# Kernel tuning notes

Hardware: AMD Instinct MI355X
Metric: run time of the kernel (lower is better)

Reference implementation:

```python
"""Hybrid streaming-encoder trunk: DEPTH layers of a Griffin-style gated parallel-branch block.

Each layer:
  h  = x + W_out( sigmoid(gA) * PoolMixer(u_pool) + sigmoid(gB) * DiffAttn(q, k, v) )
       where [u_pool | q | k | v | gA | gB] = RMSNorm(x) @ W_in  (one combined input projection)
  x' = h + SwiGLU(RMSNorm(h))
All token mixers are chunk-causal with CHUNK = 64 frames.

Inputs:  x (BATCH, SEQ, D_MODEL) float32 plus per-layer stacked parameters.
Output:  (BATCH, SEQ, D_MODEL).
"""
import math
import jax, jax.numpy as jnp
from jax import lax
import numpy as np

D_MODEL = 1024
BATCH = 1
SEQ = 16384
DEPTH = 4

CHUNK = 64
QBLK = 128
POOL_WIDTH = D_MODEL
POOL_GROUPS = 4
POOL_GROUP = POOL_WIDTH // POOL_GROUPS
POOL_WINDOWS = (2, 4, 8, 16)
DIFF_QK_DIM = 128
DIFF_V_DIM = 2 * DIFF_QK_DIM
DIFF_HEADS = D_MODEL // DIFF_V_DIM
DIFF_QK_WIDTH = DIFF_HEADS * 2 * DIFF_QK_DIM
DIFF_V_WIDTH = DIFF_HEADS * DIFF_V_DIM
ROT_DIM = DIFF_QK_DIM // 4
ROPE_THETA = 500000.0
N_BRANCHES = 2
IN_WIDTH = POOL_WIDTH + 2 * DIFF_QK_WIDTH + DIFF_V_WIDTH + N_BRANCHES * D_MODEL
FFN_HIDDEN = -(-8 * D_MODEL // (3 * 256)) * 256
NORM_EPS = 1e-6


def rmsnorm(x, g):
    xf = x.astype(jnp.float32)
    y = xf * lax.rsqrt(jnp.mean(xf * xf, axis=-1, keepdims=True) + NORM_EPS)
    return (y * g.astype(jnp.float32)).astype(x.dtype)


def rotary_tables(seq, dtype):
    pos = jnp.arange(seq, dtype=jnp.float32)
    inv_freq = ROPE_THETA ** (-jnp.arange(0, ROT_DIM, 2, dtype=jnp.float32) / ROT_DIM)
    ang = pos[:, None] * inv_freq[None, :]
    return jnp.cos(ang).astype(dtype), jnp.sin(ang).astype(dtype)


def apply_partial_rotary(t, cos, sin):
    half = ROT_DIM // 2
    t1, t2, rest = t[..., :half], t[..., half:ROT_DIM], t[..., ROT_DIM:]
    return jnp.concatenate([t1 * cos - t2 * sin, t2 * cos + t1 * sin, rest], axis=-1)


def pool_mixer(u, w_pool, scale):
    b, s, _ = u.shape
    ug = u.reshape(b, s, POOL_GROUPS, POOL_GROUP)
    t_idx = jnp.arange(s, dtype=jnp.float32)[None, :, None]
    outs = []
    for gi, w in enumerate(POOL_WINDOWS):
        xg = ug[:, :, gi, :].astype(jnp.float32)
        c = jnp.cumsum(xg, axis=1)
        c_shift = jnp.pad(c, ((0, 0), (w, 0), (0, 0)))[:, :s]
        count = jnp.minimum(t_idx + 1.0, float(w))
        outs.append((c - c_shift) / count - xg)
    pooled = jnp.stack(outs, axis=2).astype(u.dtype)
    y = jnp.einsum('bsgc,gcd->bsgd', pooled, w_pool)
    return y.reshape(b, s, POOL_WIDTH) * scale


def diff_attention(q, k, v, lam):
    b, h, _, s, d = q.shape
    nblk = s // QBLK
    chunk_ids = jnp.arange(s) // CHUNK
    qb = q.reshape(b, h, 2, nblk, QBLK, d).transpose(3, 0, 1, 2, 4, 5)
    qc = chunk_ids.reshape(nblk, QBLK)
    scale = DIFF_QK_DIM ** -0.5
    neg = jnp.finfo(jnp.float32).min

    def one_block(args):
        qi, ci = args
        sc = jnp.einsum('bhcqd,bhckd->bhcqk', qi, k).astype(jnp.float32) * scale
        mask = ci[:, None] >= chunk_ids[None, :]
        p = jax.nn.softmax(jnp.where(mask, sc, neg), axis=-1)
        a = p[:, :, 0] - lam * p[:, :, 1]
        return jnp.einsum('bhqk,bhkv->bhqv', a.astype(v.dtype), v)

    out = lax.map(one_block, (qb, qc))
    return out.transpose(1, 2, 0, 3, 4).reshape(b, h, s, DIFF_V_DIM)


def setup_inputs(seed: int = 0) -> dict:
    key = jax.random.key(seed)
    ks = jax.random.split(key, 16)
    f32 = jnp.float32
    nrm = lambda k, shp, std: jax.random.normal(k, shp, f32) * std
    return {
        "x": jax.random.normal(ks[0], (BATCH, SEQ, D_MODEL), f32),
        "norm1_g": 1.0 + nrm(ks[1], (DEPTH, D_MODEL), 0.02),
        "w_in": nrm(ks[2], (DEPTH, D_MODEL, IN_WIDTH), D_MODEL ** -0.5),
        "q_norm_g": 1.0 + nrm(ks[3], (DEPTH, DIFF_QK_DIM), 0.02),
        "k_norm_g": 1.0 + nrm(ks[4], (DEPTH, DIFF_QK_DIM), 0.02),
        "lam_q1": nrm(ks[5], (DEPTH, DIFF_QK_DIM), 0.1),
        "lam_k1": nrm(ks[6], (DEPTH, DIFF_QK_DIM), 0.1),
        "lam_q2": nrm(ks[7], (DEPTH, DIFF_QK_DIM), 0.1),
        "lam_k2": nrm(ks[8], (DEPTH, DIFF_QK_DIM), 0.1),
        "subln_g": 1.0 + nrm(ks[9], (DEPTH, DIFF_V_DIM), 0.02),
        "pool_w": nrm(ks[10], (DEPTH, POOL_GROUPS, POOL_GROUP, POOL_GROUP), POOL_GROUP ** -0.5),
        "pool_scale": 1.0 + nrm(ks[11], (DEPTH, POOL_WIDTH), 0.02),
        "w_out": nrm(ks[12], (DEPTH, D_MODEL, D_MODEL), D_MODEL ** -0.5),
        "norm2_g": 1.0 + nrm(ks[13], (DEPTH, D_MODEL), 0.02),
        "w_ffn_in": nrm(ks[14], (DEPTH, D_MODEL, 2 * FFN_HIDDEN), D_MODEL ** -0.5),
        "w_ffn_out": nrm(ks[15], (DEPTH, FFN_HIDDEN, D_MODEL), FFN_HIDDEN ** -0.5),
    }


def reference(x, norm1_g, w_in, q_norm_g, k_norm_g, lam_q1, lam_k1, lam_q2, lam_k2,
              subln_g, pool_w, pool_scale, w_out, norm2_g, w_ffn_in, w_ffn_out):
    b, s, _ = x.shape
    cos, sin = rotary_tables(s, x.dtype)
    splits = np.cumsum([POOL_WIDTH, DIFF_QK_WIDTH, DIFF_QK_WIDTH, DIFF_V_WIDTH, D_MODEL]).tolist()
    for i in range(DEPTH):
        lam_init = 0.8 - 0.6 * math.exp(-0.3 * i)
        xn = rmsnorm(x, norm1_g[i])
        proj = xn @ w_in[i]
        u_pool, q, k, v, g_a, g_b = jnp.split(proj, splits, axis=-1)
        q = q.reshape(b, s, DIFF_HEADS, 2, DIFF_QK_DIM).transpose(0, 2, 3, 1, 4)
        k = k.reshape(b, s, DIFF_HEADS, 2, DIFF_QK_DIM).transpose(0, 2, 3, 1, 4)
        q = apply_partial_rotary(rmsnorm(q, q_norm_g[i]), cos, sin)
        k = apply_partial_rotary(rmsnorm(k, k_norm_g[i]), cos, sin)
        v = v.reshape(b, s, DIFF_HEADS, DIFF_V_DIM).transpose(0, 2, 1, 3)
        lam = (jnp.exp(jnp.sum(lam_q1[i].astype(jnp.float32) * lam_k1[i].astype(jnp.float32)))
               - jnp.exp(jnp.sum(lam_q2[i].astype(jnp.float32) * lam_k2[i].astype(jnp.float32)))
               + lam_init)
        o = diff_attention(q, k, v, lam)
        o = rmsnorm(o, subln_g[i]) * (1.0 - lam_init)
        attn_out = o.transpose(0, 2, 1, 3).reshape(b, s, DIFF_V_WIDTH)
        pool_out = pool_mixer(u_pool, pool_w[i], pool_scale[i])
        merged = jax.nn.sigmoid(g_a) * pool_out + jax.nn.sigmoid(g_b) * attn_out
        x = x + merged @ w_out[i]
        hn = rmsnorm(x, norm2_g[i])
        gate, up = jnp.split(hn @ w_ffn_in[i], 2, axis=-1)
        x = x + (jax.nn.silu(gate) * up) @ w_ffn_out[i]
    return x
```

## Files before the change

kernel.hip:

```cpp
#include <hip/hip_runtime.h>
#include <hip/hip_cooperative_groups.h>
#include <cstdio>
#include <cstdint>
#include <cmath>
namespace cg = cooperative_groups;

#define LAS __attribute__((address_space(3)))
typedef unsigned short bf16_t;
typedef short bf16x8 __attribute__((ext_vector_type(8)));
typedef float f32x4 __attribute__((ext_vector_type(4)));
typedef float f32x16 __attribute__((ext_vector_type(16)));
typedef unsigned u32x4 __attribute__((ext_vector_type(4)));
typedef unsigned u32x2 __attribute__((ext_vector_type(2)));

constexpr int M = 16384, D = 1024, NIN = 6144, FF = 2816, NFF2 = 5632, DEPTH = 4;
constexpr float NORM_EPS = 1e-6f;
constexpr float QSC = 0.08838834764831845f * 1.4426950408889634f;
constexpr size_t ACT_ELEMS = (size_t)M * D;

constexpr size_t MiB = 1u << 20;
constexpr size_t SZ_WIN = (size_t)NIN * D * 2, SZ_WOUT = (size_t)D * D * 2, SZ_WFF = (size_t)NFF2 * D * 2, SZ_WFO = (size_t)D * FF * 2, SZ_POOL = 4 * 256 * 256 * 2;
constexpr size_t OFF_WIN = 0, OFF_WOUT = OFF_WIN + SZ_WIN, OFF_WFF = OFF_WOUT + SZ_WOUT, OFF_WFO = OFF_WFF + SZ_WFF, OFF_POOL = OFF_WFO + SZ_WFO, LAYER_W = OFF_POOL + SZ_POOL;
static_assert(LAYER_W == 31 * MiB, "weights per layer");
constexpr size_t WS_W = 0;
constexpr size_t WS_ACT = 124 * MiB;
constexpr size_t WS_ATTN = WS_ACT + 6 * 32 * MiB;
constexpr size_t WS_XB = WS_ATTN + 32 * MiB;
constexpr size_t WS_SSQ = WS_XB + 32 * MiB;
constexpr size_t WS_COS = WS_SSQ + 4 * M * 4;
constexpr size_t WS_SIN = WS_COS + (size_t)M * 16 * 4;
constexpr size_t WS_BAR = WS_SIN + (size_t)M * 16 * 4;
constexpr size_t WS_BAR_BYTES = 16384;
constexpr size_t WS_END = WS_BAR + WS_BAR_BYTES;
constexpr size_t WS_FFACT = WS_ACT;
constexpr size_t WS_MERGED = WS_ACT + 32 * MiB;
constexpr size_t WS_POOLED = WS_ACT + 64 * MiB;
static_assert((size_t)M * FF * 2 <= 96 * MiB, "ffn activation overlay");

constexpr int RING_BYTES = 131072, XL_OFF = RING_BYTES, XL_BYTES = 8192, LDS_BYTES = 147456;
constexpr int NWAVES = 8, NTHREADS = 512, GRID = 256;

__device__ __forceinline__ unsigned cvt_pk_bf16(float lo, float hi) { unsigned r; asm volatile("v_cvt_pk_bf16_f32 %0, %1, %2" : "=v"(r) : "v"(lo), "v"(hi)); return r; }
__device__ __forceinline__ float bf_lo(unsigned w) { return __uint_as_float(w << 16); }
__device__ __forceinline__ float bf_hi(unsigned w) { return __uint_as_float(w & 0xffff0000u); }
__device__ __forceinline__ u32x4 pack8(const f32x4 a, const f32x4 b) { u32x4 w; w.x = cvt_pk_bf16(a[0], a[1]); w.y = cvt_pk_bf16(a[2], a[3]); w.z = cvt_pk_bf16(b[0], b[1]); w.w = cvt_pk_bf16(b[2], b[3]); return w; }
__device__ __forceinline__ void unpack8(const u32x4 w, f32x4& a, f32x4& b) { a = (f32x4){bf_lo(w.x), bf_hi(w.x), bf_lo(w.y), bf_hi(w.y)}; b = (f32x4){bf_lo(w.z), bf_hi(w.z), bf_lo(w.w), bf_hi(w.w)}; }
__device__ __forceinline__ float sigmoidf_(float x) { return __builtin_amdgcn_rcpf(1.0f + __builtin_amdgcn_exp2f(-1.4426950408889634f * x)); }
__device__ __forceinline__ int lane_id() { int r; asm volatile("v_mbcnt_lo_u32_b32 %0, -1, 0\n\tv_mbcnt_hi_u32_b32 %0, -1, %0" : "=v"(r)); return r; }
#define XB_TMO      128
#define XB_XCNT(j)  (256  + 64 * (j))
#define XB_XSUB(j)  (1280 + 64 * (j))
#define XB_XGEN(j)  (2304 + 64 * (j))
#define XB_TOP      3328
#define XB_TOPGEN   3392
#define XCD_BAR_WORDS 3456
#define XB_SPIN_CAP (1u << 22)
__device__ __forceinline__ unsigned xb_ld(unsigned* p)              { return __hip_atomic_load(p, __ATOMIC_RELAXED, __HIP_MEMORY_SCOPE_AGENT); }
__device__ __forceinline__ unsigned xb_add(unsigned* p, unsigned v) { return __hip_atomic_fetch_add(p, v, __ATOMIC_RELAXED, __HIP_MEMORY_SCOPE_AGENT); }
__device__ __forceinline__ unsigned xb_xcc_id() { return (unsigned)__builtin_amdgcn_s_getreg((3 << 11) | 20) & 0xFu; }
#define XB_SPIN(cond, bar) do { unsigned _sp = 0; while (cond) { __builtin_amdgcn_s_sleep(1); \
    if ((++_sp & 255u) == 0u) { if (xb_ld(&(bar)[XB_TMO])) break; if (_sp > XB_SPIN_CAP) { atomicAdd(&(bar)[XB_TMO], 1u); break; } } } } while (0)
__device__ __forceinline__ void xcd_barrier_complete(unsigned* bar, unsigned x, unsigned& nloc, unsigned& nx) {
    const unsigned G = gridDim.x;
    unsigned sum, cnt, mine, sp = 0u;
    for (;;) {
        sum = 0u; cnt = 0u; mine = 0u;
#pragma unroll
        for (unsigned j = 0; j < 16; ++j) { const unsigned c = xb_ld(&bar[XB_XCNT(j)]); sum += c; cnt += (c > 0u) ? 1u : 0u; mine = (j == x) ? c : mine; }
        if (sum == G) break;
        __builtin_amdgcn_s_sleep(1);
        if ((++sp & 255u) == 0u) { if (xb_ld(&bar[XB_TMO])) break; if (sp > XB_SPIN_CAP) { atomicAdd(&bar[XB_TMO], 1u); break; } }
    }
    nloc = mine > 0u ? mine : 1u; nx = cnt > 0u ? cnt : 1u;
}
__device__ __forceinline__ void grid_barrier(unsigned* bar, volatile LAS unsigned* st, int wv) {
    asm volatile("s_waitcnt vmcnt(0) lgkmcnt(0)" ::: "memory");
    __syncthreads();
    if (wv == 0) {
        if (lane_id() == 0) {
            const unsigned x = xb_xcc_id();
            unsigned nloc = st[0], nx = st[1];
            if (nloc == 0u) { xcd_barrier_complete(bar, x, nloc, nx); st[0] = nloc; st[1] = nx; }
            const unsigned old = xb_add(&bar[XB_XSUB(x)], 1u);
            const unsigned gen = old / nloc;
            if (old + 1u == (gen + 1u) * nloc) {
                __builtin_amdgcn_fence(__ATOMIC_RELEASE, "agent");
                asm volatile("s_waitcnt vmcnt(0)" ::: "memory");
                const unsigned og = xb_add(&bar[XB_TOP], 1u);
                const unsigned tg = og / nx;
                if (og + 1u == (tg + 1u) * nx) xb_add(&bar[XB_TOPGEN], 1u);
                else XB_SPIN(xb_ld(&bar[XB_TOPGEN]) == tg, bar);
                __builtin_amdgcn_fence(__ATOMIC_ACQUIRE, "agent");
                xb_add(&bar[XB_XGEN(x)], 1u);
                asm volatile("s_waitcnt vmcnt(0)" ::: "memory");
            } else {
                XB_SPIN(xb_ld(&bar[XB_XGEN(x)]) == gen, bar);
                __builtin_amdgcn_fence(__ATOMIC_ACQUIRE, "agent");
                asm volatile("s_waitcnt vmcnt(0)" ::: "memory");
            }
        }
    }
    __syncthreads();
}
__device__ __forceinline__ float xor32_sum(float v) { auto rr = __builtin_amdgcn_permlane32_swap(__float_as_uint(v), __float_as_uint(v), false, false); return __uint_as_float(rr[0]) + __uint_as_float(rr[1]); }
__device__ __forceinline__ float xor32_get(float v, int hi) { auto rr = __builtin_amdgcn_permlane32_swap(__float_as_uint(v), __float_as_uint(v), false, false); return hi ? __uint_as_float(rr[0]) : __uint_as_float(rr[1]); }
__device__ __forceinline__ float xor16_sum(float v) { return v + __uint_as_float((unsigned)__builtin_amdgcn_ds_swizzle((int)__float_as_uint(v), 0x401F)); }
__device__ __forceinline__ float wave_sum_rl(float v) { float s = 0.f;
#pragma unroll
    for (int i = 0; i < 64; ++i) s += __uint_as_float((unsigned)__builtin_amdgcn_readlane((int)__float_as_uint(v), i));
    return s; }
__device__ __forceinline__ float wave_max_rl(float v) { float s = 0.f;
#pragma unroll
    for (int i = 0; i < 64; ++i) s = fmaxf(s, __uint_as_float((unsigned)__builtin_amdgcn_readlane((int)__float_as_uint(v), i)));
    return s; }
#define LDS_BAR() do { asm volatile("s_waitcnt lgkmcnt(0)" ::: "memory"); __builtin_amdgcn_s_barrier(); asm volatile("" ::: "memory"); } while (0)

namespace pg8 {
constexpr int BM = 256, BK = 64, HALF = 128, HTB = HALF * BK * 2, NXCD = 8, WGM = 8;
__device__ __forceinline__ int lds_byte(int r, int c) { const int st = (r >> 4) * 2 + (c >> 5), rr = r & 15, cc = c & 31, ob = rr * 64 + cc * 2; return st * 1024 + (ob ^ (((ob >> 9) & 1) << 5)); }
__device__ __forceinline__ void stage_rc(int b, int& R, int& C) { const int st = b / 1024, sb = b % 1024, swz = sb ^ (((sb >> 9) & 1) << 5); R = (st >> 1) * 16 + swz / 64; C = (st & 1) * 32 + (swz % 64) / 2; }
__device__ __forceinline__ int perm32(int rho) { const int n = rho >> 4, i = rho & 15; return 8 * (i >> 2) + 4 * n + (i & 3); }

// ... 395 lines not shown
                    const int ks = i - 8;
                    if (ks == 0) s1 = __builtin_amdgcn_mfma_f32_32x32x16_bf16(kf[i % 3], qr[0], f32x16{}, 0, 0, 0);
                    else s1 = __builtin_amdgcn_mfma_f32_32x32x16_bf16(kf[i % 3], qr[ks], s1, 0, 0, 0);
                    s0[2 * ks] = __builtin_amdgcn_exp2f(SHIFT ? s0[2 * ks] - cshift : s0[2 * ks]); s0[2 * ks + 1] = __builtin_amdgcn_exp2f(SHIFT ? s0[2 * ks + 1] - cshift : s0[2 * ks + 1]);
                    if (ks >= 1) { sa += s0[2 * ks - 2] + s0[2 * ks - 1]; pw[(ks - 1) >> 2][(ks - 1) & 3] = cvtpk_s(s0[2 * ks - 2], s0[2 * ks - 1]); }
                }
                ATT_SB();
            }
#pragma unroll
            for (int j = 0; j < 32; ++j) {
                if (j + 2 < 32) ATT_VFRAG(vf[(j + 2) % 3], j + 2);
                if ((j & 3) == 1 && j < 16) { if (has_next) { switch (4 + (j >> 2)) {
                    case 0: dma_piece<0>(kvo, vvo, kbn, vbn, kdn, vdn); break; case 1: dma_piece<1>(kvo, vvo, kbn, vbn, kdn, vdn); break;
                    case 2: dma_piece<2>(kvo, vvo, kbn, vbn, kdn, vdn); break; case 3: dma_piece<3>(kvo, vvo, kbn, vbn, kdn, vdn); break;
                    case 4: dma_piece<4>(kvo, vvo, kbn, vbn, kdn, vdn); break; case 5: dma_piece<5>(kvo, vvo, kbn, vbn, kdn, vdn); break;
                    case 6: dma_piece<6>(kvo, vvo, kbn, vbn, kdn, vdn); break; default: dma_piece<7>(kvo, vvo, kbn, vbn, kdn, vdn); break; } } }
                o[j & 7] = __builtin_amdgcn_mfma_f32_32x32x16_bf16(vf[j % 3], __builtin_bit_cast(bf16x8, pw[j >> 3]), o[j & 7], 0, 0, 0);
                if (j == 0) { sa += s0[14] + s0[15]; pw[1][3] = cvtpk_s(s0[14], s0[15]); }
                if (j < 16) s1[j] = __builtin_amdgcn_exp2f(SHIFT ? s1[j] - cshift : s1[j]);
                if (j >= 1 && j < 17) sb += s1[j - 1];
                if (j >= 2 && j < 18 && !(j & 1)) pw[2 + ((j - 2) >> 3)][((j - 2) & 7) >> 1] = cvtpk_s(s1[j - 2], s1[j - 1]);
                ATT_SB();
            }
            lsum += sa + sb;
#undef ATT_KFRAG
#undef ATT_VFRAG
        }
    }
#undef ATT_SB
    const float l = xor32_sum(lsum);
    const float inv = 1.0f / l;
    ATT_WAIT_BAR();
    LAS f32x4* X = (LAS f32x4*)shm;
    if (comp == 1) {
        const float sc = inv * lam;
#pragma unroll
        for (int d0 = 0; d0 < 8; ++d0)
#pragma unroll
            for (int r4 = 0; r4 < 4; ++r4)
                { X[(w * 32 + d0 * 4 + r4) * 64 + lane] = (f32x4){o[d0][4 * r4] * sc, o[d0][4 * r4 + 1] * sc, o[d0][4 * r4 + 2] * sc, o[d0][4 * r4 + 3] * sc}; __builtin_amdgcn_sched_barrier(0); }
    }
    ATT_WAIT_BAR();
    if (comp == 0) {
        float ss = 0.f;
#pragma unroll
        for (int d0 = 0; d0 < 8; ++d0)
#pragma unroll
            for (int r4 = 0; r4 < 4; ++r4) {
                const f32x4 x = X[(w * 32 + d0 * 4 + r4) * 64 + lane];
#pragma unroll
                for (int i = 0; i < 4; ++i) { const float dd = o[d0][4 * r4 + i] * inv - x[i]; o[d0][4 * r4 + i] = dd; ss += dd * dd; }
                if (r4 == 3) __builtin_amdgcn_sched_barrier(0);
            }
        ss = xor32_sum(ss);
        const float rstd = __builtin_amdgcn_rsqf(ss * (1.0f / 256.0f) + NORM_EPS) * osc;
        bf16_t* orow = O + (size_t)(q0 + 32 * w + r32) * D + h * 256 + 4 * hi;
#pragma unroll
        for (int d0 = 0; d0 < 8; ++d0)
#pragma unroll
            for (int r4 = 0; r4 < 4; ++r4) {
                const int dv = 32 * d0 + 8 * r4;
                const f32x4 g4 = *(const f32x4*)(subg + dv + 4 * hi);
                u32x2 wv; wv.x = cvt_pk_bf16(o[d0][4 * r4] * rstd * g4[0], o[d0][4 * r4 + 1] * rstd * g4[1]); wv.y = cvt_pk_bf16(o[d0][4 * r4 + 2] * rstd * g4[2], o[d0][4 * r4 + 3] * rstd * g4[3]);
                *(u32x2*)(orow + dv) = wv;
                if (r4 == 3) __builtin_amdgcn_sched_barrier(0);
            }
    }
    ATT_WAIT_BAR();
#undef ATT_DMA
}

template <int IDX> __device__ __forceinline__ void dma_piece2(unsigned kvo, unsigned vvo, const char* kbn, const char* vbn, unsigned kdn, unsigned vdn) {
    unsigned keep, tv;
    if constexpr (IDX < 2) {
        constexpr int dl = IDX * 16; const unsigned dst = kdn + IDX * 0x400;
        asm volatile("s_mov_b32 %0, m0\n\ts_mov_b32 m0, %3\n\tv_add_u32 %1, %4, %2\n\ts_nop 0\n\tglobal_load_lds_dwordx4 %1, %5\n\ts_mov_b32 m0, %0"
                     : "=&s"(keep), "=&v"(tv) : "v"(kvo), "s"(dst), "i"(dl), "s"(kbn) : "memory");
    } else {
        constexpr int dl = (IDX - 2) * 0x8000; const unsigned dst = vdn + (IDX - 2) * 0x400;
        asm volatile("s_mov_b32 %0, m0\n\ts_mov_b32 m0, %3\n\tv_add_u32 %1, %4, %2\n\ts_nop 0\n\tglobal_load_lds_dwordx4 %1, %5\n\ts_mov_b32 m0, %0"
                     : "=&s"(keep), "=&v"(tv) : "v"(vvo), "s"(dst), "i"(dl), "s"(vbn) : "memory");
    }
}
template <bool SHIFT> __device__ __forceinline__ void attn_item2(int h, int comp, int qb, const bf16_t* Q, const bf16_t* Kt, const bf16_t* V, bf16_t* O, char* shm, float oscale, float cshift, int wv) {
    constexpr int STG = 49152, VOFF = 16384;
    int tid_ = (wv << 6) | lane_id(); asm volatile("" : "+v"(tid_));
    const int tid = tid_, lane = tid & 63, r32 = lane & 31, hi = lane >> 5;
    const int wid = __builtin_amdgcn_readfirstlane(tid >> 6);
    const int q0 = qb * 256;
    const unsigned lds0 = (unsigned)(uintptr_t)shm;
    const lds_cptr shm3 = (lds_cptr)shm;
    const unsigned kvo = (unsigned)(lane * D + wid * 16) * 2u;
    const unsigned vvo = (unsigned)((lane >> 2) * D + wid * 32 + (lane & 3) * 8) * 2u;
    const char* kbase = (const char*)(Kt + h * 256 + comp * 128);
    const char* vbase = (const char*)(V + h * 256);
    const int NT = 4 * qb + 4, NTw = 4 * qb + 1 + (wid >> 1);
    {
        const unsigned kd0 = (unsigned)__builtin_amdgcn_readfirstlane(lds0 + wid * 2048), vd0 = (unsigned)__builtin_amdgcn_readfirstlane(lds0 + VOFF + wid * 4096);
        dma_piece2<0>(kvo, vvo, kbase, vbase, kd0, vd0); dma_piece2<1>(kvo, vvo, kbase, vbase, kd0, vd0); dma_piece2<2>(kvo, vvo, kbase, vbase, kd0, vd0);
        dma_piece2<3>(kvo, vvo, kbase, vbase, kd0, vd0); dma_piece2<4>(kvo, vvo, kbase, vbase, kd0, vd0); dma_piece2<5>(kvo, vvo, kbase, vbase, kd0, vd0);
    }
    bf16x8 qr[8];
    { const bf16_t* qp = Q + (size_t)(q0 + 32 * wid + r32) * D + h * 256 + comp * 128 + hi * 8;
#pragma unroll
      for (int ks = 0; ks < 8; ++ks) qr[ks] = *(const bf16x8*)(qp + ks * 16); }
    f32x16 o[8];
#pragma unroll
    for (int d0 = 0; d0 < 8; ++d0) o[d0] = f32x16{};
    float lsum = 0.f;
    const int koff = hi * 1024 + r32 * 16;
    const int voff = VOFF + ((r32 >> 4) & 1) * 32 + (r32 & 3) * 8 + (4 * hi + ((r32 & 15) >> 2)) * 64;
#define ATT_SB() __builtin_amdgcn_sched_barrier(0)
#define ATT_KFRAG(i_) (*(const LAS bf16x8*)(kb + ((i_) & 7) * 2048 + ((i_) >> 3) * 512))
#define ATT_VFRAG(dst, j_) do { const v4i16_t lo_ = vtr(vb + ((j_) & 7) * 4096 + ((j_) >> 3) * 1024), hh_ = vtr(vb + ((j_) & 7) * 4096 + ((j_) >> 3) * 1024 + 512); \
        dst = (bf16x8){lo_[0], lo_[1], lo_[2], lo_[3], hh_[0], hh_[1], hh_[2], hh_[3]}; } while (0)
#define ATT_P2(ix) dma_piece2<ix>(kvo, vvo, kbn, vbn, kdn, vdn)
    for (int t = 0; t < NT; ++t) {
        const int st = (t & 1) * STG;
        ATT_WAIT_BAR();
        const bool has_next = (t + 1 < NT);
        const char* kbn = kbase + (size_t)(t + 1) * (KV * D * 2); const char* vbn = vbase + (size_t)(t + 1) * (KV * D * 2);
        const unsigned kdn = (unsigned)__builtin_amdgcn_readfirstlane(lds0 + (STG - st) + wid * 2048), vdn = (unsigned)__builtin_amdgcn_readfirstlane(lds0 + (STG - st) + VOFF + wid * 4096);
        if (t >= NTw) { if (has_next) { ATT_P2(0); ATT_P2(1); ATT_P2(2); ATT_P2(3); ATT_P2(4); ATT_P2(5); } }
        if (t < NTw) {
            const lds_cptr kb = shm3 + st + koff;
            const lds_cptr vb = shm3 + st + voff;
            f32x16 s0, s1;
            u32x4 pw[4];
            bf16x8 kf[3], vf[3];
            float sa = 0.f, sb = 0.f;
            kf[0] = ATT_KFRAG(0); kf[1] = ATT_KFRAG(1);
#pragma unroll
            for (int i = 0; i < 16; ++i) {
                if (i + 2 < 16) kf[(i + 2) % 3] = ATT_KFRAG(i + 2);
                if (i == 4) { if (has_next) ATT_P2(0); }
                if (i == 12) { if (has_next) ATT_P2(1); }
                if (i == 14) ATT_VFRAG(vf[0], 0);
                if (i == 15) ATT_VFRAG(vf[1], 1);
                if (i < 8) {
                    if (i == 0) s0 = __builtin_amdgcn_mfma_f32_32x32x16_bf16(kf[0], qr[0], f32x16{}, 0, 0, 0);
                    else s0 = __builtin_amdgcn_mfma_f32_32x32x16_bf16(kf[i % 3], qr[i], s0, 0, 0, 0);
                } else {
                    const int ks = i - 8;
                    if (ks == 0) s1 = __builtin_amdgcn_mfma_f32_32x32x16_bf16(kf[i % 3], qr[0], f32x16{}, 0, 0, 0);
                    else s1 = __builtin_amdgcn_mfma_f32_32x32x16_bf16(kf[i % 3], qr[ks], s1, 0, 0, 0);
                    s0[2 * ks] = __builtin_amdgcn_exp2f(SHIFT ? s0[2 * ks] - cshift : s0[2 * ks]); s0[2 * ks + 1] = __builtin_amdgcn_exp2f(SHIFT ? s0[2 * ks + 1] - cshift : s0[2 * ks + 1]);
                    if (ks >= 1) { sa += s0[2 * ks - 2] + s0[2 * ks - 1]; pw[(ks - 1) >> 2][(ks - 1) & 3] = cvtpk_s(s0[2 * ks - 2], s0[2 * ks - 1]); }
                }
                ATT_SB();
            }
#pragma unroll
            for (int j = 0; j < 32; ++j) {
                if (j + 2 < 32) ATT_VFRAG(vf[(j + 2) % 3], j + 2);
                if (j == 1) { if (has_next) ATT_P2(2); }
                if (j == 5) { if (has_next) ATT_P2(3); }
                if (j == 9) { if (has_next) ATT_P2(4); }
                if (j == 13) { if (has_next) ATT_P2(5); }
                o[j & 7] = __builtin_amdgcn_mfma_f32_32x32x16_bf16(vf[j % 3], __builtin_bit_cast(bf16x8, pw[j >> 3]), o[j & 7], 0, 0, 0);
                if (j == 0) { sa += s0[14] + s0[15]; pw[1][3] = cvtpk_s(s0[14], s0[15]); }
                if (j < 16) s1[j] = __builtin_amdgcn_exp2f(SHIFT ? s1[j] - cshift : s1[j]);
                if (j >= 1 && j < 17) sb += s1[j - 1];
                if (j >= 2 && j < 18 && !(j & 1)) pw[2 + ((j - 2) >> 3)][((j - 2) & 7) >> 1] = cvtpk_s(s1[j - 2], s1[j - 1]);
                ATT_SB();
            }
            lsum += sa + sb;
        }
    }
#undef ATT_SB
#undef ATT_KFRAG
#undef ATT_VFRAG
#undef ATT_P2
    const float sc = oscale / xor32_sum(lsum);
    ATT_WAIT_BAR();
    LAS unsigned char* stg = (LAS unsigned char*)shm + wid * 16896;
#pragma unroll
    for (int d0 = 0; d0 < 8; ++d0)
#pragma unroll
        for (int r4 = 0; r4 < 4; ++r4) {
            const int dv = 32 * d0 + 8 * r4 + 4 * hi;
            u32x2 wv2; wv2.x = cvt_pk_bf16(o[d0][4 * r4] * sc, o[d0][4 * r4 + 1] * sc); wv2.y = cvt_pk_bf16(o[d0][4 * r4 + 2] * sc, o[d0][4 * r4 + 3] * sc);
            *(LAS u32x2*)(stg + r32 * 528 + dv * 2) = wv2;
            if (r4 == 3) __builtin_amdgcn_sched_barrier(0);
        }
    asm volatile("s_waitcnt lgkmcnt(0)" ::: "memory");
    bf16_t* obase = O + (size_t)(q0 + 32 * wid) * D + h * 256 + (lane & 31) * 8;
#pragma unroll
    for (int i = 0; i < 16; ++i) {
        const int row = 2 * i + (lane >> 5);
        const u32x4 v = *(const LAS u32x4*)(stg + row * 528 + (lane & 31) * 16);
        *(u32x4*)(obase + (size_t)row * D) = v;
    }
    ATT_WAIT_BAR();
}
}

struct Args { const float* in[16]; float* out; unsigned char* ws; float invf[16]; };

__device__ __forceinline__ float wave_sum(float v) {
#pragma unroll
    for (int o = 1; o < 64; o <<= 1) v += __shfl_xor(v, o);
    return v;
}
__device__ __forceinline__ float wave_max(float v) {
#pragma unroll
    for (int o = 1; o < 64; o <<= 1) v = fmaxf(v, __shfl_xor(v, o));
    return v;
}
__device__ __forceinline__ unsigned f2bf(float f) { unsigned u = __builtin_bit_cast(unsigned, f); return (u + 0x7fffu + ((u >> 16) & 1u)) >> 16; }
__device__ __forceinline__ unsigned pk2(float lo, float hi) { return f2bf(lo) | (f2bf(hi) << 16); }

__device__ __forceinline__ void p0_transpose_item(const float* W, int K, int N, bf16_t* WT, int dest_row0, const float* gk, LAS float* scr, int k0, int n0, int lane) {
    float wv_[32];
    const float* wp = W + (size_t)(k0 + (lane >> 5)) * N + n0 + (lane & 31);
#pragma unroll
    for (int i = 0; i < 32; ++i) wv_[i] = wp[(size_t)(2 * i) * N];
    if (gk) {
#pragma unroll
        for (int i = 0; i < 32; ++i) wv_[i] *= gk[k0 + 2 * i + (lane >> 5)];
    }
#pragma unroll
    for (int i = 0; i < 32; ++i) scr[(2 * i + (lane >> 5)) * 33 + (lane & 31)] = wv_[i];
    asm volatile("s_waitcnt lgkmcnt(0)" ::: "memory");
    const int c = lane & 7;
#pragma unroll
    for (int j = 0; j < 4; ++j) { const int n = (lane >> 3) + 8 * j; const LAS float* s = scr + (8 * c) * 33 + n;
        u32x4 o; o.x = cvt_pk_bf16(s[0 * 33], s[1 * 33]); o.y = cvt_pk_bf16(s[2 * 33], s[3 * 33]); o.z = cvt_pk_bf16(s[4 * 33], s[5 * 33]); o.w = cvt_pk_bf16(s[6 * 33], s[7 * 33]);
        *(u32x4*)(WT + (size_t)(dest_row0 + n) * K + k0 + 8 * c) = o; }
    asm volatile("s_waitcnt lgkmcnt(0)" ::: "memory");
}

__device__ __forceinline__ void sincos_d(float angf, float& sn, float& cs) {
    const double a = (double)angf;
    const double n = rint(a * 0.63661977236758134308);
    double r = fma(-n, 1.57079632679489655800, a); r = fma(-n, 6.12323399573676603587e-17, r);
    const int q = ((int)n) & 3;
    const double r2 = r * r;
    const double sp = r * (1.0 + r2 * (-1.0 / 6 + r2 * (1.0 / 120 + r2 * (-1.0 / 5040 + r2 * (1.0 / 362880 + r2 * (-1.0 / 39916800 + r2 * (1.0 / 6227020800.0)))))));
    const double cp = 1.0 + r2 * (-0.5 + r2 * (1.0 / 24 + r2 * (-1.0 / 720 + r2 * (1.0 / 40320 + r2 * (-1.0 / 3628800 + r2 * (1.0 / 479001600.0 + r2 * (-1.0 / 87178291200.0)))))));
    const double s_ = (q == 0) ? sp : (q == 1) ? cp : (q == 2) ? -sp : -cp;
    const double c_ = (q == 0) ? cp : (q == 1) ? -sp : (q == 2) ? -cp : sp;
    sn = (float)s_; cs = (float)c_;
}

__device__ __forceinline__ void pooled_tile(const bf16_t* up, bf16_t* pooled, int pm, int g, int tid) {
    asm volatile("" : "+v"(tid));
    const int col = 256 * g + 8 * (tid & 31), wdw = 2 << g, t0 = 256 * pm + 16 * (tid >> 5);
    f32x4 sA = {0.f, 0.f, 0.f, 0.f}, sB = {0.f, 0.f, 0.f, 0.f};
    for (int i = 1; i <= wdw; ++i) { const int t = t0 - i; if (t >= 0) { f32x4 a, b; unpack8(*(const u32x4*)(up + (size_t)t * D + col), a, b); sA += a; sB += b; } }
#pragma unroll 4
    for (int tt = 0; tt < 16; ++tt) {
        const int t = t0 + tt;
        f32x4 ca, cb; unpack8(*(const u32x4*)(up + (size_t)t * D + col), ca, cb);
        sA += ca; sB += cb;
        if (t - wdw >= 0) { f32x4 a, b; unpack8(*(const u32x4*)(up + (size_t)(t - wdw) * D + col), a, b); sA -= a; sB -= b; }
// ... 22 lines not shown
    volatile LAS unsigned* bst = (volatile LAS unsigned*)(lds + LDS_BYTES - 16);
    if (wv == 0) { if (lane_id() == 0) { bst[0] = 0u; bst[1] = 0u; KARGS(ap0); (void)xb_add((unsigned*)(ap0->ws + WS_BAR) + XB_XCNT(xb_xcc_id()), 1u); } }
    __syncthreads();
#define GRID_BAR() do { KARGS(apb); grid_barrier((unsigned*)(apb->ws + WS_BAR), bst, wv); } while (0)
    if (gridDim.x == 0x7fffffffu) grid.sync();

    {
        KARGS(ap);
        unsigned char* ws = ap->ws;
        const int bx = blockIdx.x, G = gridDim.x, vcu = (bx % 8) * (G / 8) + bx / 8;
        int tid = (wv << 6) | lane_id(); asm volatile("" : "+v"(tid));
        const int lane = tid & 63, wave = wv;
        LAS float* scr = (LAS float*)(lds + wave * 16384);
        const int gw = vcu * NWAVES + wave, NGW = G * NWAVES;
        constexpr int I_IN = 16 * 192, I_OUT = 16 * 32, I_FF = 16 * 176, I_FO = 44 * 32, I_PL = 128, I_LAYER = I_IN + I_OUT + I_FF + I_FO + I_PL;
        for (int it = gw; it < DEPTH * I_LAYER; it += NGW) {
            const int L = it / I_LAYER; int r = it % I_LAYER;
            unsigned char* wl = ws + WS_W + (size_t)L * LAYER_W;
            if (r < I_IN) { const int kb = r / 192, nb = r % 192;
                p0_transpose_item(ap->in[2] + (size_t)L * D * NIN, D, NIN, (bf16_t*)(wl + OFF_WIN), 32 * nb, ap->in[1] + L * D, scr, 64 * kb, 32 * nb, lane); continue; }
            r -= I_IN;
            if (r < I_OUT) { const int kb = r / 32, nb = r % 32;
                p0_transpose_item(ap->in[12] + (size_t)L * D * D, D, D, (bf16_t*)(wl + OFF_WOUT), 32 * nb, nullptr, scr, 64 * kb, 32 * nb, lane); continue; }
            r -= I_OUT;
            if (r < I_FF) { const int kb = r / 176, nb = r % 176; const int n0 = 32 * nb, up = (n0 >= FF) ? 1 : 0, j = n0 - up * FF;
                p0_transpose_item(ap->in[14] + (size_t)L * D * NFF2, D, NFF2, (bf16_t*)(wl + OFF_WFF), 256 * (j / 128) + 128 * up + (j % 128), ap->in[13] + L * D, scr, 64 * kb, n0, lane); continue; }
            r -= I_FF;
            if (r < I_FO) { const int kb = r / 32, nb = r % 32;
                p0_transpose_item(ap->in[15] + (size_t)L * FF * D, FF, D, (bf16_t*)(wl + OFF_WFO), 32 * nb, nullptr, scr, 64 * kb, 32 * nb, lane); continue; }
            r -= I_FO;
            { const int gg = r / 32, rr = r % 32, kb = rr / 8, nb = rr % 8;
                p0_transpose_item(ap->in[10] + (size_t)L * 4 * 65536 + (size_t)gg * 65536, 256, 256, (bf16_t*)(wl + OFF_POOL) + (size_t)gg * 65536, 32 * nb, nullptr, scr, 64 * kb, 32 * nb, lane); }
        }
        const float* x_in = ap->in[0];
        bf16_t* xb = (bf16_t*)(ws + WS_XB); float* ssq = (float*)(ws + WS_SSQ);
        for (int m = gw; m < M; m += NGW) {
            const f32x4* xr = (const f32x4*)(x_in + (size_t)m * D) + lane;
            float s = 0.f;
#pragma unroll
            for (int j = 0; j < 4; ++j) { const f32x4 v = xr[64 * j]; s += (v[0] * v[0] + v[1] * v[1]) + (v[2] * v[2] + v[3] * v[3]);
                u32x2 w2; w2.x = cvt_pk_bf16(v[0], v[1]); w2.y = cvt_pk_bf16(v[2], v[3]); *((u32x2*)(xb + (size_t)m * D) + lane + 64 * j) = w2; }
            s = wave_sum(s);
            if (lane < 4) ssq[(size_t)lane * M + m] = (lane == 0) ? s : 0.f;
        }
        float* rcos = (float*)(ws + WS_COS); float* rsin = (float*)(ws + WS_SIN);
        for (int idx = vcu * NTHREADS + tid; idx < M * 16; idx += G * NTHREADS) {
            const int pos = idx >> 4, j = idx & 15;
            const float ang = (float)pos * ap->invf[j];
            float sn, cs; sincos_d(ang, sn, cs);
            rcos[idx] = cs; rsin[idx] = sn;
        }
    }
    GRID_BAR();

#pragma unroll 1
    for (int L = 0; L < DEPTH; ++L) {
        {
            KARGS(ap); unsigned char* ws = ap->ws; unsigned char* wl = ws + WS_W + (size_t)L * LAYER_W;
            pg8::Gemm g{(const bf16_t*)(ws + WS_XB), (const bf16_t*)(wl + OFF_WIN), D, D, D, 0};
            int bxl = blockIdx.x; asm volatile("" : "+s"(bxl)); pg8::StaticOrder S; S.init(M, NIN, GRID, bxl);
            pg8::EpiIn E{ws, ap->in[3] + L * 128, ap->in[4] + L * 128, xl};
            fill_rstd(xl, (const float*)(ws + WS_SSQ), S, (wv << 6) | lane_id());
            pg8::gemm_phase<pg8::EpiIn, true>(lds, g, S, E, wv);
        }
        GRID_BAR();
        {
            KARGS(ap); unsigned char* ws = ap->ws;
            int ln = lane_id(); asm volatile("" : "+v"(ln));
            const float lam_init = 0.8f - 0.6f * expf(-0.3f * (float)L);
            const float* lq1 = ap->in[5] + L * 128; const float* lk1 = ap->in[6] + L * 128; const float* lq2 = ap->in[7] + L * 128; const float* lk2 = ap->in[8] + L * 128;
            const float d1 = wave_sum_rl(lq1[ln] * lk1[ln] + lq1[ln + 64] * lk1[ln + 64]);
            const float d2 = wave_sum_rl(lq2[ln] * lk2[ln] + lq2[ln + 64] * lk2[ln + 64]);
            const float lam = expf(d1) - expf(d2) + lam_init;
            const float* gq = ap->in[3] + L * 128; const float* gk = ap->in[4] + L * 128;
            const float mq = wave_max_rl(fmaxf(fabsf(gq[ln]), fabsf(gq[ln + 64]))), mk = wave_max_rl(fmaxf(fabsf(gk[ln]), fabsf(gk[ln + 64])));
            const float cshift = 11.313708498984761f * 1.4426950408889634f * mq * mk;
            int bx = blockIdx.x; asm volatile("" : "+s"(bx)); const int vcu = (bx % 8) * (GRID / 8) + bx / 8;
            const int hc = vcu >> 5, p = vcu & 31, h = hc >> 1, comp = hc & 1;
            const bf16_t* act0 = (const bf16_t*)(ws + WS_ACT);
            const bf16_t* Qb = act0 + ACT_ELEMS; const bf16_t* Kb = act0 + 2 * ACT_ELEMS; const bf16_t* Vb = act0 + 3 * ACT_ELEMS;
            bf16_t* Oc = (bf16_t*)(ws + (comp ? WS_XB : WS_ATTN));
            const float oscale = comp ? lam : 1.0f;
            if (cshift <= 64.0f) {
                att::attn_item2<false>(h, comp, 63 - p, Qb, Kb, Vb, Oc, (char*)lds_raw, oscale, 0.0f, wv);
                att::attn_item2<false>(h, comp, p, Qb, Kb, Vb, Oc, (char*)lds_raw, oscale, 0.0f, wv);
            } else {
                att::attn_item2<true>(h, comp, 63 - p, Qb, Kb, Vb, Oc, (char*)lds_raw, oscale, cshift, wv);
                att::attn_item2<true>(h, comp, p, Qb, Kb, Vb, Oc, (char*)lds_raw, oscale, cshift, wv);
            }
        }
        GRID_BAR();
        {
            KARGS(ap); unsigned char* ws = ap->ws; unsigned char* wl = ws + WS_W + (size_t)L * LAYER_W;
            bf16_t* act0 = (bf16_t*)(ws + WS_ACT);
            int bxl = blockIdx.x; asm volatile("" : "+s"(bxl)); pg8::StaticOrder S; S.init(M, D, GRID, bxl);
            pg8::Unit u;
            (void)S.next(0, u); pooled_tile(act0, (bf16_t*)(ws + WS_POOLED), u.pm, u.pn, (wv << 6) | lane_id());
            asm volatile("s_waitcnt vmcnt(0)" ::: "memory");
            __syncthreads();
            pg8::Gemm g{(const bf16_t*)(ws + WS_POOLED), (const bf16_t*)(wl + OFF_POOL), D, 256, 256, 256};
            pg8::EpiMerge E{act0 + 4 * ACT_ELEMS, act0 + 5 * ACT_ELEMS, (const bf16_t*)(ws + WS_ATTN), (const bf16_t*)(ws + WS_XB), ap->in[11] + L * D, ap->in[9] + L * 256, (bf16_t*)(ws + WS_MERGED),
                            1.0f - (0.8f - 0.6f * expf(-0.3f * (float)L)), xl};
            pg8::gemm_phase<pg8::EpiMerge, false>(lds, g, S, E, wv);
        }
        GRID_BAR();
        {
            KARGS(ap); unsigned char* ws = ap->ws; unsigned char* wl = ws + WS_W + (size_t)L * LAYER_W;
            pg8::Gemm g{(const bf16_t*)(ws + WS_MERGED), (const bf16_t*)(wl + OFF_WOUT), D, D, D, 0};
            int bxl = blockIdx.x; asm volatile("" : "+s"(bxl)); pg8::StaticOrder S; S.init(M, D, GRID, bxl);
            pg8::EpiRes E{(L == 0) ? ap->in[0] : (const float*)ap->out, ap->out, (bf16_t*)(ws + WS_XB), (float*)(ws + WS_SSQ), lds};
            pg8::gemm_phase<pg8::EpiRes, false>(lds, g, S, E, wv);
        }
        GRID_BAR();
        {
            KARGS(ap); unsigned char* ws = ap->ws; unsigned char* wl = ws + WS_W + (size_t)L * LAYER_W;
            pg8::Gemm g{(const bf16_t*)(ws + WS_XB), (const bf16_t*)(wl + OFF_WFF), D, D, D, 0};
            int bxl = blockIdx.x; asm volatile("" : "+s"(bxl)); pg8::StaticOrder S; S.init(M, NFF2, GRID, bxl);
            pg8::EpiSwiGLU E{(bf16_t*)(ws + WS_FFACT), xl};
            fill_rstd(xl, (const float*)(ws + WS_SSQ), S, (wv << 6) | lane_id());
            pg8::gemm_phase<pg8::EpiSwiGLU, true>(lds, g, S, E, wv);
        }
        GRID_BAR();
        {
            KARGS(ap); unsigned char* ws = ap->ws; unsigned char* wl = ws + WS_W + (size_t)L * LAYER_W;
            pg8::Gemm g{(const bf16_t*)(ws + WS_FFACT), (const bf16_t*)(wl + OFF_WFO), FF, FF, FF, 0};
            int bxl = blockIdx.x; asm volatile("" : "+s"(bxl)); pg8::StaticOrder S; S.init(M, D, GRID, bxl);
            pg8::EpiRes E{(const float*)ap->out, ap->out, (bf16_t*)(ws + WS_XB), (float*)(ws + WS_SSQ), lds};
            pg8::gemm_phase<pg8::EpiRes, false>(lds, g, S, E, wv);
        }
        if (L + 1 < DEPTH) GRID_BAR();
    }
}

extern "C" void kernel_launch(void* const* d_in, const int* in_sizes, int n_in, void* d_out, int out_size, void* d_ws, size_t ws_size, hipStream_t stream) {
    static int ready = 0;
    if (ready == 0) {
        if (n_in != 16 || in_sizes[0] != M * D || out_size != M * D || ws_size < WS_END) {
            fprintf(stderr, "kernel_launch: unexpected shapes (n_in %d, in0 %d, out %d, ws %zu < %zu); nothing launched\n", n_in, n_in > 0 ? in_sizes[0] : -1, out_size, ws_size, (size_t)WS_END); ready = -1; return; }
        if (hipFuncSetAttribute((const void*)fwd_megakernel, hipFuncAttributeMaxDynamicSharedMemorySize, LDS_BYTES) != hipSuccess) { fprintf(stderr, "kernel_launch: hipFuncSetAttribute failed\n"); ready = -1; return; }
        int dev = 0, cus = 0, per_cu = 0;
        (void)hipGetDevice(&dev); (void)hipDeviceGetAttribute(&cus, hipDeviceAttributeMultiprocessorCount, dev);
        (void)hipOccupancyMaxActiveBlocksPerMultiprocessor(&per_cu, (const void*)fwd_megakernel, NTHREADS, LDS_BYTES);
        if (cus * per_cu < GRID) fprintf(stderr, "kernel_launch: note: %d CUs x %d blocks/CU < grid %d\n", cus, per_cu, GRID);
        (void)hipGetLastError();
        ready = 1;
    }
    if (ready < 0) return;
    if (hipMemsetAsync((char*)d_ws + WS_BAR, 0, WS_BAR_BYTES, stream) != hipSuccess) { fprintf(stderr, "kernel_launch: hipMemsetAsync failed\n"); return; }
    Args a{};
    for (int i = 0; i < 16; ++i) a.in[i] = (const float*)d_in[i];
    a.out = (float*)d_out; a.ws = (unsigned char*)d_ws;
    for (int j = 0; j < 16; ++j) a.invf[j] = (float)pow(500000.0, -(double)j / 16.0);
    void* kargs[] = {&a};
    hipError_t e = hipLaunchCooperativeKernel((const void*)fwd_megakernel, dim3(GRID), dim3(NTHREADS), kargs, LDS_BYTES, stream);
    if (e != hipSuccess) fprintf(stderr, "kernel_launch: cooperative launch failed: %s\n", hipGetErrorString(e));
}
```

Measured before the change: 5.670 ms.

## Triple-buffer attention KV ring and defer second PV half on upper waves

```diff
diff --git a/kernel.hip b/kernel.hip
--- a/kernel.hip
+++ b/kernel.hip
@@ -37,7 +37,7 @@
 constexpr size_t WS_POOLED = WS_ACT + 64 * MiB;
 static_assert((size_t)M * FF * 2 <= 96 * MiB, "ffn activation overlay");
 
-constexpr int RING_BYTES = 131072, XL_OFF = RING_BYTES, XL_BYTES = 8192, LDS_BYTES = 147456;
+constexpr int RING_BYTES = 131072, XL_OFF = RING_BYTES, XL_BYTES = 8192, LDS_BYTES = 163840;
 constexpr int NWAVES = 8, NTHREADS = 512, GRID = 256;
 
 __device__ __forceinline__ unsigned cvt_pk_bf16(float lo, float hi) { unsigned r; asm volatile("v_cvt_pk_bf16_f32 %0, %1, %2" : "=v"(r) : "v"(lo), "v"(hi)); return r; }
@@ -599,7 +599,7 @@
                      : "=&s"(keep), "=&v"(tv) : "v"(vvo), "s"(dst), "i"(dl), "s"(vbn) : "memory");
     }
 }
-template <bool SHIFT> __device__ __forceinline__ void attn_item2(int h, int comp, int qb, const bf16_t* Q, const bf16_t* Kt, const bf16_t* V, bf16_t* O, char* shm, float oscale, float cshift, int wv) {
+template <bool SHIFT, bool LATE> __device__ __forceinline__ void attn_item2(int h, int comp, int qb, const bf16_t* Q, const bf16_t* Kt, const bf16_t* V, bf16_t* O, char* shm, float oscale, float cshift, int wv) {
     constexpr int STG = 49152, VOFF = 16384;
     int tid_ = (wv << 6) | lane_id(); asm volatile("" : "+v"(tid_));
     const int tid = tid_, lane = tid & 63, r32 = lane & 31, hi = lane >> 5;
@@ -611,7 +611,7 @@
     const unsigned vvo = (unsigned)((lane >> 2) * D + wid * 32 + (lane & 3) * 8) * 2u;
     const char* kbase = (const char*)(Kt + h * 256 + comp * 128);
     const char* vbase = (const char*)(V + h * 256);
-    const int NT = 4 * qb + 4, NTw = 4 * qb + 1 + (wid >> 1);
+    const int NT = 4 * qb + 4, NTw = 4 * qb + 1 + (wv >> 1);
     {
         const unsigned kd0 = (unsigned)__builtin_amdgcn_readfirstlane(lds0 + wid * 2048), vd0 = (unsigned)__builtin_amdgcn_readfirstlane(lds0 + VOFF + wid * 4096);
         dma_piece2<0>(kvo, vvo, kbase, vbase, kd0, vd0); dma_piece2<1>(kvo, vvo, kbase, vbase, kd0, vd0); dma_piece2<2>(kvo, vvo, kbase, vbase, kd0, vd0);
@@ -629,64 +629,80 @@
     const int voff = VOFF + ((r32 >> 4) & 1) * 32 + (r32 & 3) * 8 + (4 * hi + ((r32 & 15) >> 2)) * 64;
 #define ATT_SB() __builtin_amdgcn_sched_barrier(0)
 #define ATT_KFRAG(i_) (*(const LAS bf16x8*)(kb + ((i_) & 7) * 2048 + ((i_) >> 3) * 512))
-#define ATT_VFRAG(dst, j_) do { const v4i16_t lo_ = vtr(vb + ((j_) & 7) * 4096 + ((j_) >> 3) * 1024), hh_ = vtr(vb + ((j_) & 7) * 4096 + ((j_) >> 3) * 1024 + 512); \
+#define ATT_VFRAG(dst, vb_, j_) do { const v4i16_t lo_ = vtr((vb_) + ((j_) & 7) * 4096 + ((j_) >> 3) * 1024), hh_ = vtr((vb_) + ((j_) & 7) * 4096 + ((j_) >> 3) * 1024 + 512); \
         dst = (bf16x8){lo_[0], lo_[1], lo_[2], lo_[3], hh_[0], hh_[1], hh_[2], hh_[3]}; } while (0)
 #define ATT_P2(ix) dma_piece2<ix>(kvo, vvo, kbn, vbn, kdn, vdn)
+#define ATT_QK_PVA(PRE) do { \
+            const lds_cptr kb = shm3 + st + koff; const lds_cptr vb = shm3 + st + voff; \
+            f32x16 s0, s1; float sa = 0.f, sb = 0.f; bf16x8 kf[3]; \
+            kf[0] = ATT_KFRAG(0); kf[1] = ATT_KFRAG(1); \
+            _Pragma("unroll") for (int i = 0; i < 16; ++i) { \
+                if (i + 2 < 16) kf[(i + 2) % 3] = ATT_KFRAG(i + 2); \
+                if (i == 4) { if (has_next) ATT_P2(0); } \
+                if (i == 12) { if (has_next) ATT_P2(1); } \
+                if (i == 14) ATT_VFRAG(vf[0], vb, 0); \
+                if (i == 15) ATT_VFRAG(vf[1], vb, 1); \
+                if (i < 8) { \
+                    if (i == 0) s0 = __builtin_amdgcn_mfma_f32_32x32x16_bf16(kf[0], qr[0], f32x16{}, 0, 0, 0); \
+                    else s0 = __builtin_amdgcn_mfma_f32_32x32x16_bf16(kf[i % 3], qr[i], s0, 0, 0, 0); \
+                } else { \
+                    const int ks = i - 8; \
+                    if (ks == 0) s1 = __builtin_amdgcn_mfma_f32_32x32x16_bf16(kf[i % 3], qr[0], f32x16{}, 0, 0, 0); \
+                    else s1 = __builtin_amdgcn_mfma_f32_32x32x16_bf16(kf[i % 3], qr[ks], s1, 0, 0, 0); \
+                    s0[2 * ks] = __builtin_amdgcn_exp2f(SHIFT ? s0[2 * ks] - cshift : s0[2 * ks]); s0[2 * ks + 1] = __builtin_amdgcn_exp2f(SHIFT ? s0[2 * ks + 1] - cshift : s0[2 * ks + 1]); \
+                    if (ks >= 1) { sa += s0[2 * ks - 2] + s0[2 * ks - 1]; pw[(ks - 1) >> 2][(ks - 1) & 3] = cvtpk_s(s0[2 * ks - 2], s0[2 * ks - 1]); } \
+                } \
+                ATT_SB(); \
+            } \
+            _Pragma("unroll") for (int j = 0; j < 16; ++j) { \
+                if (j + 2 < 16 || (PRE)) ATT_VFRAG(vf[(j + 2) % 3], vb, j + 2); \
+                if (j == 1) { if (has_next) ATT_P2(2); } \
+                if (j == 5) { if (has_next) ATT_P2(3); } \
+                if (j == 9) { if (has_next) ATT_P2(4); } \
+                if (j == 13) { if (has_next) ATT_P2(5); } \
+                o[j & 7] = __builtin_amdgcn_mfma_f32_32x32x16_bf16(vf[j % 3], __builtin_bit_cast(bf16x8, pw[j >> 3]), o[j & 7], 0, 0, 0); \
+                if (j == 0) { sa += s0[14] + s0[15]; pw[1][3] = cvtpk_s(s0[14], s0[15]); } \
+                s1[j] = __builtin_amdgcn_exp2f(SHIFT ? s1[j] - cshift : s1[j]); \
+                if (j >= 1) sb += s1[j - 1]; \
+                if (j >= 2 && !(j & 1)) pw[2 + ((j - 2) >> 3)][((j - 2) & 7) >> 1] = cvtpk_s(s1[j - 2], s1[j - 1]); \
+                ATT_SB(); \
+            } \
+            sb += s1[15]; pw[3][3] = cvtpk_s(s1[14], s1[15]); \
+            lsum += sa + sb; \
+            ATT_SB(); \
+        } while (0)
+#define ATT_PVB(vb_, PRO) do { \
+            if (PRO) { ATT_VFRAG(vf[16 % 3], (vb_), 16); ATT_VFRAG(vf[17 % 3], (vb_), 17); } \
+            __builtin_amdgcn_s_setprio(1);        \
+            _Pragma("unroll") for (int j = 16; j < 32; ++j) { \
+                if (j + 2 < 32) ATT_VFRAG(vf[(j + 2) % 3], (vb_), j + 2); \
+                o[j & 7] = __builtin_amdgcn_mfma_f32_32x32x16_bf16(vf[j % 3], __builtin_bit_cast(bf16x8, pw[j >> 3]), o[j & 7], 0, 0, 0); \
+                ATT_SB(); \
+            } \
+            __builtin_amdgcn_s_setprio(0); \
+        } while (0)
+    u32x4 pw[4];
+    bf16x8 vf[3];
+    constexpr bool late = LATE;
+    int st = 0, stp = 2 * STG, stn = STG;
     for (int t = 0; t < NT; ++t) {
-        const int st = (t & 1) * STG;
         ATT_WAIT_BAR();
         const bool has_next = (t + 1 < NT);
         const char* kbn = kbase + (size_t)(t + 1) * (KV * D * 2); const char* vbn = vbase + (size_t)(t + 1) * (KV * D * 2);
-        const unsigned kdn = (unsigned)__builtin_amdgcn_readfirstlane(lds0 + (STG - st) + wid * 2048), vdn = (unsigned)__builtin_amdgcn_readfirstlane(lds0 + (STG - st) + VOFF + wid * 4096);
-        if (t >= NTw) { if (has_next) { ATT_P2(0); ATT_P2(1); ATT_P2(2); ATT_P2(3); ATT_P2(4); ATT_P2(5); } }
-        if (t < NTw) {
-            const lds_cptr kb = shm3 + st + koff;
-            const lds_cptr vb = shm3 + st + voff;
-            f32x16 s0, s1;
-            u32x4 pw[4];
-            bf16x8 kf[3], vf[3];
-            float sa = 0.f, sb = 0.f;
-            kf[0] = ATT_KFRAG(0); kf[1] = ATT_KFRAG(1);
-#pragma unroll
-            for (int i = 0; i < 16; ++i) {
-                if (i + 2 < 16) kf[(i + 2) % 3] = ATT_KFRAG(i + 2);
-                if (i == 4) { if (has_next) ATT_P2(0); }
-                if (i == 12) { if (has_next) ATT_P2(1); }
-                if (i == 14) ATT_VFRAG(vf[0], 0);
-                if (i == 15) ATT_VFRAG(vf[1], 1);
-                if (i < 8) {
-                    if (i == 0) s0 = __builtin_amdgcn_mfma_f32_32x32x16_bf16(kf[0], qr[0], f32x16{}, 0, 0, 0);
-                    else s0 = __builtin_amdgcn_mfma_f32_32x32x16_bf16(kf[i % 3], qr[i], s0, 0, 0, 0);
-                } else {
-                    const int ks = i - 8;
-                    if (ks == 0) s1 = __builtin_amdgcn_mfma_f32_32x32x16_bf16(kf[i % 3], qr[0], f32x16{}, 0, 0, 0);
-                    else s1 = __builtin_amdgcn_mfma_f32_32x32x16_bf16(kf[i % 3], qr[ks], s1, 0, 0, 0);
-                    s0[2 * ks] = __builtin_amdgcn_exp2f(SHIFT ? s0[2 * ks] - cshift : s0[2 * ks]); s0[2 * ks + 1] = __builtin_amdgcn_exp2f(SHIFT ? s0[2 * ks + 1] - cshift : s0[2 * ks + 1]);
-                    if (ks >= 1) { sa += s0[2 * ks - 2] + s0[2 * ks - 1]; pw[(ks - 1) >> 2][(ks - 1) & 3] = cvtpk_s(s0[2 * ks - 2], s0[2 * ks - 1]); }
-                }
-                ATT_SB();
-            }
-#pragma unroll
-            for (int j = 0; j < 32; ++j) {
-                if (j + 2 < 32) ATT_VFRAG(vf[(j + 2) % 3], j + 2);
-                if (j == 1) { if (has_next) ATT_P2(2); }
-                if (j == 5) { if (has_next) ATT_P2(3); }
-                if (j == 9) { if (has_next) ATT_P2(4); }
-                if (j == 13) { if (has_next) ATT_P2(5); }
-                o[j & 7] = __builtin_amdgcn_mfma_f32_32x32x16_bf16(vf[j % 3], __builtin_bit_cast(bf16x8, pw[j >> 3]), o[j & 7], 0, 0, 0);
-                if (j == 0) { sa += s0[14] + s0[15]; pw[1][3] = cvtpk_s(s0[14], s0[15]); }
-                if (j < 16) s1[j] = __builtin_amdgcn_exp2f(SHIFT ? s1[j] - cshift : s1[j]);
-                if (j >= 1 && j < 17) sb += s1[j - 1];
-                if (j >= 2 && j < 18 && !(j & 1)) pw[2 + ((j - 2) >> 3)][((j - 2) & 7) >> 1] = cvtpk_s(s1[j - 2], s1[j - 1]);
-                ATT_SB();
-            }
-            lsum += sa + sb;
-        }
-    }
+        const unsigned kdn = (unsigned)__builtin_amdgcn_readfirstlane(lds0 + stn + wid * 2048), vdn = (unsigned)__builtin_amdgcn_readfirstlane(lds0 + stn + VOFF + wid * 4096);
+        if (late) { if (t >= 1 && t - 1 < NTw) ATT_PVB(shm3 + stp + voff, true); }
+        if (t < NTw) ATT_QK_PVA(false);
+        else if (has_next) { ATT_P2(0); ATT_P2(1); ATT_P2(2); ATT_P2(3); ATT_P2(4); ATT_P2(5); }
+        if (!late) { if (t < NTw) ATT_PVB(shm3 + st + voff, true); }
+        stp = st; st = stn; stn = (stn == 2 * STG) ? 0 : stn + STG;
+    }
+    if (late) { if (NT - 1 < NTw) ATT_PVB(shm3 + stp + voff, true); }
 #undef ATT_SB
 #undef ATT_KFRAG
 #undef ATT_VFRAG
 #undef ATT_P2
+#undef ATT_QK_PVA
+#undef ATT_PVB
     const float sc = oscale / xor32_sum(lsum);
     ATT_WAIT_BAR();
     LAS unsigned char* stg = (LAS unsigned char*)shm + wid * 16896;
@@ -875,11 +891,11 @@
             bf16_t* Oc = (bf16_t*)(ws + (comp ? WS_XB : WS_ATTN));
             const float oscale = comp ? lam : 1.0f;
             if (cshift <= 64.0f) {
-                att::attn_item2<false>(h, comp, 63 - p, Qb, Kb, Vb, Oc, (char*)lds_raw, oscale, 0.0f, wv);
-                att::attn_item2<false>(h, comp, p, Qb, Kb, Vb, Oc, (char*)lds_raw, oscale, 0.0f, wv);
+                if (wv >= 4) { att::attn_item2<false, true>(h, comp, 63 - p, Qb, Kb, Vb, Oc, (char*)lds_raw, oscale, 0.0f, wv); att::attn_item2<false, true>(h, comp, p, Qb, Kb, Vb, Oc, (char*)lds_raw, oscale, 0.0f, wv); }
+                else         { att::attn_item2<false, false>(h, comp, 63 - p, Qb, Kb, Vb, Oc, (char*)lds_raw, oscale, 0.0f, wv); att::attn_item2<false, false>(h, comp, p, Qb, Kb, Vb, Oc, (char*)lds_raw, oscale, 0.0f, wv); }
             } else {
-                att::attn_item2<true>(h, comp, 63 - p, Qb, Kb, Vb, Oc, (char*)lds_raw, oscale, cshift, wv);
-                att::attn_item2<true>(h, comp, p, Qb, Kb, Vb, Oc, (char*)lds_raw, oscale, cshift, wv);
+                if (wv >= 4) { att::attn_item2<true, true>(h, comp, 63 - p, Qb, Kb, Vb, Oc, (char*)lds_raw, oscale, cshift, wv); att::attn_item2<true, true>(h, comp, p, Qb, Kb, Vb, Oc, (char*)lds_raw, oscale, cshift, wv); }
+                else         { att::attn_item2<true, false>(h, comp, 63 - p, Qb, Kb, Vb, Oc, (char*)lds_raw, oscale, cshift, wv); att::attn_item2<true, false>(h, comp, p, Qb, Kb, Vb, Oc, (char*)lds_raw, oscale, cshift, wv); }
             }
         }
         GRID_BAR();
```

Result: no change. 5.606 ms (-1.1%).
